# Kernel tuning notes

Measured on AMD Instinct MI355X. Metric: run time of the kernel, lower is better.

## Reference

```python
"""Hybrid streaming-encoder layer: parallel head groups (Hymba-style) mixing a
chunked gMLP spatial-gating mixer and DeepSeek-V3-style multi-head latent
attention, each branch widened with a SiLU gate path (Mamba-block style).

Input  x: (BATCH, SEQ, D_MODEL) float32
Output  : (BATCH, SEQ, D_MODEL) float32
All mixing is chunk-causal with CHUNK = 64 frames.
"""
import math
import jax, jax.numpy as jnp
from jax import lax
import numpy as np

D_MODEL = 1024
BATCH = 4
SEQ = 8192
DEPTH = 1

CHUNK = 64
Q_BLOCK = 128
EPS = 1e-6

MLA_HEADS = 8
QK_NOPE_DIM = 64
QK_ROPE_DIM = 32
V_HEAD_DIM = 128
Q_LORA_RANK = 384
KV_LORA_RANK = 256
MLA_WIDTH = MLA_HEADS * V_HEAD_DIM
ROPE_THETA = 10000.0

GMLP_GROUPS = 8
GMLP_GROUP_DIM = 128
GMLP_WIDTH = GMLP_GROUPS * GMLP_GROUP_DIM
SPATIAL_BLOCK = 128

D_MIX = MLA_WIDTH + GMLP_WIDTH

IN_SPLITS = (
    Q_LORA_RANK,
    KV_LORA_RANK,
    QK_ROPE_DIM,
    MLA_WIDTH,
    GMLP_WIDTH,
    GMLP_WIDTH,
    GMLP_WIDTH,
)
D_IN = sum(IN_SPLITS)


def rms_norm(x, g):
    xf = x.astype(jnp.float32)
    y = xf * lax.rsqrt(jnp.mean(xf * xf, axis=-1, keepdims=True) + EPS)
    return (y * g.astype(jnp.float32)).astype(x.dtype)


def layer_norm(x, g, b):
    xf = x.astype(jnp.float32)
    mu = jnp.mean(xf, axis=-1, keepdims=True)
    var = jnp.mean(jnp.square(xf - mu), axis=-1, keepdims=True)
    y = (xf - mu) * lax.rsqrt(var + EPS)
    return (y * g.astype(jnp.float32) + b.astype(jnp.float32)).astype(x.dtype)


def rope_tables(seq):
    pos = jnp.arange(seq, dtype=jnp.float32)
    inv_freq = ROPE_THETA ** (-jnp.arange(0, QK_ROPE_DIM, 2, dtype=jnp.float32) / QK_ROPE_DIM)
    ang = pos[:, None] * inv_freq[None, :]
    return jnp.cos(ang), jnp.sin(ang)


def apply_rope(x, cos, sin):
    xf = x.astype(jnp.float32)
    x1, x2 = jnp.split(xf, 2, axis=-1)
    out = jnp.concatenate([x1 * cos - x2 * sin, x1 * sin + x2 * cos], axis=-1)
    return out.astype(x.dtype)


def mla_branch(q_lat, kv_lat, k_rope_raw, q_norm_g, w_uq, kv_norm_g, w_ukv):
    """Multi-head latent attention with block-causal chunk mask.
    q_lat (B,S,Q_LORA_RANK), kv_lat (B,S,KV_LORA_RANK), k_rope_raw (B,S,R).
    Returns (B,S,MLA_WIDTH)."""
    b, s, _ = q_lat.shape
    cos, sin = rope_tables(s)
    q = jnp.einsum("bsr,rd->bsd", rms_norm(q_lat, q_norm_g), w_uq)
    q = q.reshape(b, s, MLA_HEADS, QK_NOPE_DIM + QK_ROPE_DIM)
    q_nope, q_rope = q[..., :QK_NOPE_DIM], q[..., QK_NOPE_DIM:]
    q_rope = apply_rope(q_rope, cos[None, :, None, :], sin[None, :, None, :])
    k_rope = apply_rope(k_rope_raw, cos[None], sin[None])
    kv = jnp.einsum("bsr,rd->bsd", rms_norm(kv_lat, kv_norm_g), w_ukv)
    kv = kv.reshape(b, s, MLA_HEADS, QK_NOPE_DIM + V_HEAD_DIM)
    k_nope, v = kv[..., :QK_NOPE_DIM], kv[..., QK_NOPE_DIM:]

    scale = 1.0 / math.sqrt(QK_NOPE_DIM + QK_ROPE_DIM)
    n_blocks = s // Q_BLOCK
    k_chunk = jnp.arange(s) // CHUNK
    qn_blocks = q_nope.reshape(b, n_blocks, Q_BLOCK, MLA_HEADS, QK_NOPE_DIM).transpose(1, 0, 2, 3, 4)
    qr_blocks = q_rope.reshape(b, n_blocks, Q_BLOCK, MLA_HEADS, QK_ROPE_DIM).transpose(1, 0, 2, 3, 4)
    starts = jnp.arange(n_blocks, dtype=jnp.int32) * Q_BLOCK

    def attend(args):
        qn, qr, start = args
        sc = (jnp.einsum("bqhd,bkhd->bhqk", qn, k_nope)
              + jnp.einsum("bqhr,bkr->bhqk", qr, k_rope)).astype(jnp.float32) * scale
        q_chunk = (start + jnp.arange(Q_BLOCK)) // CHUNK
        mask = k_chunk[None, :] <= q_chunk[:, None]
        sc = jnp.where(mask[None, None], sc, jnp.float32(-1e30))
        p = jax.nn.softmax(sc, axis=-1).astype(v.dtype)
        return jnp.einsum("bhqk,bkhd->bqhd", p, v)

    out = lax.map(attend, (qn_blocks, qr_blocks, starts))
    return out.transpose(1, 0, 2, 3, 4).reshape(b, s, MLA_WIDTH)


def gmlp_branch(u, v, ln_g, ln_b, w_spatial, b_spatial):
    """Chunked spatial gating unit: u * (W_s v + b) over blocks of 128
    positions, one masked 128x128 position-mixing matrix per channel group.
    u, v (B,S,GMLP_WIDTH) already GELU-activated. Returns (B,S,GMLP_WIDTH)."""
    b, s, _ = u.shape
    v = layer_norm(v, ln_g, ln_b)
    nc = s // SPATIAL_BLOCK
    v = v.reshape(b, nc, SPATIAL_BLOCK, GMLP_GROUPS, GMLP_GROUP_DIM)
    t_idx = jnp.arange(SPATIAL_BLOCK) // CHUNK
    mask = (t_idx[None, :] <= t_idx[:, None]).astype(w_spatial.dtype)
    ws = w_spatial * mask[None]
    mixed = jnp.einsum("gts,bcsgd->bctgd", ws, v) + b_spatial.T[None, None, :, :, None]
    return u * mixed.reshape(b, s, GMLP_WIDTH)


def setup_inputs(seed: int = 0) -> dict:
    key = jax.random.key(seed)
    ks = jax.random.split(key, 16)
    f32 = jnp.float32

    def normal(k, shape, scale):
        return jax.random.normal(k, shape, f32) * scale

    def gain(k, n):
        return 1.0 + 0.02 * jax.random.normal(k, (n,), f32)

    return {
        "x": jax.random.normal(ks[0], (BATCH, SEQ, D_MODEL), f32),
        "norm_in_g": gain(ks[1], D_MODEL),
        "w_in": normal(ks[2], (D_MODEL, D_IN), D_MODEL ** -0.5),
        "q_norm_g": gain(ks[3], Q_LORA_RANK),
        "w_uq": normal(ks[4], (Q_LORA_RANK, MLA_HEADS * (QK_NOPE_DIM + QK_ROPE_DIM)), Q_LORA_RANK ** -0.5),
        "kv_norm_g": gain(ks[5], KV_LORA_RANK),
        "w_ukv": normal(ks[6], (KV_LORA_RANK, MLA_HEADS * (QK_NOPE_DIM + V_HEAD_DIM)), KV_LORA_RANK ** -0.5),
        "gmlp_ln_g": gain(ks[7], GMLP_WIDTH),
        "gmlp_ln_b": normal(ks[8], (GMLP_WIDTH,), 0.02),
        "w_spatial": normal(ks[9], (GMLP_GROUPS, SPATIAL_BLOCK, SPATIAL_BLOCK), SPATIAL_BLOCK ** -0.5),
        "b_spatial": 1.0 + normal(ks[10], (GMLP_GROUPS, SPATIAL_BLOCK), 0.02),
        "out_norm_mla_g": gain(ks[11], MLA_WIDTH),
        "out_norm_gmlp_g": gain(ks[12], GMLP_WIDTH),
        "w_out": normal(ks[13], (D_MIX, D_MODEL), D_MIX ** -0.5),
        "final_norm_g": gain(ks[14], D_MODEL),
    }


def reference(x, norm_in_g, w_in, q_norm_g, w_uq, kv_norm_g, w_ukv,
              gmlp_ln_g, gmlp_ln_b, w_spatial, b_spatial,
              out_norm_mla_g, out_norm_gmlp_g, w_out, final_norm_g):
    h = x
    bounds = list(np.cumsum(IN_SPLITS)[:-1])
    for _ in range(DEPTH):
        y = rms_norm(h, norm_in_g)
        proj = jnp.einsum("bsd,de->bse", y, w_in)
        q_lat, kv_lat, k_rope, gate_mla, u, v, gate_gmlp = jnp.split(proj, bounds, axis=-1)

        o_mla = mla_branch(q_lat, kv_lat, k_rope, q_norm_g, w_uq, kv_norm_g, w_ukv)
        o_gmlp = gmlp_branch(jax.nn.gelu(u, approximate=False), jax.nn.gelu(v, approximate=False),
                             gmlp_ln_g, gmlp_ln_b, w_spatial, b_spatial)

        o_mla = rms_norm(o_mla, out_norm_mla_g) * jax.nn.silu(gate_mla)
        o_gmlp = rms_norm(o_gmlp, out_norm_gmlp_g) * jax.nn.silu(gate_gmlp)
        mixed = jnp.concatenate([o_mla, o_gmlp], axis=-1)
        h = h + jnp.einsum("bse,ed->bsd", mixed, w_out)
    return rms_norm(h, final_norm_g)
```

## Files before the change

kernel.hip:

```cpp
#include <hip/hip_runtime.h>
#include <hip/hip_cooperative_groups.h>
#include <cstdio>
#include <cstdint>
#include <cmath>
namespace pg8 {
#define PG8_LAS __attribute__((address_space(3)))
typedef unsigned short bf16_t;
typedef short bf16x8 __attribute__((ext_vector_type(8)));
typedef float f32x4 __attribute__((ext_vector_type(4)));
typedef unsigned u32x4 __attribute__((ext_vector_type(4)));
constexpr int BM = 256, BK = 64, HALF = 128, HTB = HALF * BK * 2  , STAGE_BYTES = 8 * HTB, NXCD = 8, WGM = 8;

__host__ __device__ __forceinline__ int lds_byte(int r, int c) { const int st = (r >> 4) * 2 + (c >> 5), rr = r & 15, cc = c & 31, ob = rr * 64 + cc * 2; return st * 1024 + (ob ^ (((ob >> 9) & 1) << 5)); }
__host__ __device__ __forceinline__ void stage_rc(int b, int& R, int& C) { const int st = b / 1024, sb = b % 1024, swz = sb ^ (((sb >> 9) & 1) << 5); R = (st >> 1) * 16 + swz / 64; C = (st & 1) * 32 + (swz % 64) / 2; }
__host__ __device__ __forceinline__ int perm32(int rho) { const int n = rho >> 4, i = rho & 15; return 8 * (i >> 2) + 4 * n + (i & 3); }

struct Unit { int pm, pn; };
struct Gemm { const bf16_t* A; const bf16_t* Bt; int M, N, K; };

struct StaticOrder {
    int nM, nN, nwg, G, c;
    __host__ __device__ void init(int M, int N, int G_, int c_) { nM = M / BM; nN = N / BM; nwg = nM * nN; G = G_; c = c_; }
    __host__ __device__ bool next(int i, Unit& u) const {
        const long L = (long)i * G + c; if (L >= nwg) return false;
// ... 323 lines not shown
#undef PG8_WAIT_L
#undef PG8_BAR
#undef PG8_SCHED
}
}
namespace att {
typedef unsigned short bf16;
using bf16x8 = __attribute__((ext_vector_type(8))) short;
using s16x4  = __attribute__((ext_vector_type(4))) short;
using f32x16 = __attribute__((ext_vector_type(16))) float;
using f32x4  = __attribute__((ext_vector_type(4))) float;
using u32x4  = __attribute__((ext_vector_type(4))) unsigned;
constexpr int NW = 8, QBLK = 32, KVBLK = 64;
constexpr int LDQ = 768, LDK = 768, LDV = 1024, LDA = 2048;
constexpr float SCALE = 0.10206207261596577f;
constexpr float THR = 8.f;
#ifndef ATT_SDEPTH
#define ATT_SDEPTH 2
#endif
constexpr int SDEPTH = ATT_SDEPTH;
constexpr int SHM_V = KVBLK * 128 * 2, SHM_K = KVBLK * 128 * 2, SHM_ATTN = 2 * SHM_V + 2 * SHM_K + NW * 64 * 4;
#define KSWZ(row, colB) ((row) * 256 + ((colB) ^ (((row) & 7) << 4)))
#define SBAR() __builtin_amdgcn_sched_barrier(0)
__device__ __forceinline__ int crow(int r, int hi) { return (r & 3) + 8 * (r >> 2) + 4 * hi; }
__device__ __forceinline__ unsigned cvtpk(float lo, float hi) { unsigned r; asm volatile("v_cvt_pk_bf16_f32 %0, %1, %2" : "=v"(r) : "v"(lo), "v"(hi)); return r; }
__device__ __forceinline__ float bf2f(bf16 v) { return __uint_as_float((unsigned)v << 16); }
__device__ __forceinline__ bf16 f2bf(float f) { return (bf16)(cvtpk(f, 0.f) & 0xffffu); }

__device__ __forceinline__ void partialSM(f32x16& p0, f32x16& p1, float& m_reg, float& mn, float& alpha) {
  constexpr float C = SCALE * 1.4426950408889634f;
  float pmax = p0[0]; for (int r = 1; r < 16; ++r) pmax = fmaxf(pmax, p0[r]); for (int r = 0; r < 16; ++r) pmax = fmaxf(pmax, p1[r]);
  { auto rr = __builtin_amdgcn_permlane32_swap(__float_as_uint(pmax), __float_as_uint(pmax), false, false);
    pmax = fmaxf(__uint_as_float(rr[0]), __uint_as_float(rr[1])); }
  if (__builtin_expect(__all(pmax - m_reg <= THR / SCALE), 1)) { mn = m_reg; alpha = 1.f; }
  else { mn = fmaxf(m_reg, pmax); alpha = __builtin_amdgcn_exp2f((m_reg - mn) * C); m_reg = mn; }
  float mnC = -mn * C;
  for (int r = 0; r < 16; ++r) p0[r] = fmaf(p0[r], C, mnC); for (int r = 0; r < 16; ++r) p1[r] = fmaf(p1[r], C, mnC);
  for (int r = 0; r < 16; ++r) p0[r] = __builtin_amdgcn_exp2f(p0[r]);
}
__device__ __forceinline__ void finishSM(f32x16& p0, f32x16& p1, float alpha, float& l_reg, bf16x8& pa0, bf16x8& pa1, bf16x8& pa2, bf16x8& pa3) {
  for (int r = 0; r < 16; ++r) p1[r] = __builtin_amdgcn_exp2f(p1[r]);
  float ps = 0; for (int r = 0; r < 16; ++r) ps += p0[r]; for (int r = 0; r < 16; ++r) ps += p1[r];
  { auto rr = __builtin_amdgcn_permlane32_swap(__float_as_uint(ps), __float_as_uint(ps), false, false);
    ps = __uint_as_float(rr[0]) + __uint_as_float(rr[1]); }
  l_reg = l_reg * alpha + ps;
#define PK4(P, BASE, OUT) do { unsigned a0 = cvtpk(P[BASE + 0], P[BASE + 1]), a1 = cvtpk(P[BASE + 2], P[BASE + 3]);   \
    unsigned b0 = cvtpk(P[BASE + 4], P[BASE + 5]), b1 = cvtpk(P[BASE + 6], P[BASE + 7]);                              \
    auto r0 = __builtin_amdgcn_permlane32_swap(a0, b0, false, false); auto r1 = __builtin_amdgcn_permlane32_swap(a1, b1, false, false); \
    u32x4 w = {r0[0], r1[0], r0[1], r1[1]}; OUT = *reinterpret_cast<bf16x8*>(&w); } while (0)
  PK4(p0, 0, pa0); PK4(p0, 8, pa1); PK4(p1, 0, pa2); PK4(p1, 8, pa3);
#undef PK4
}
__device__ __forceinline__ void qkt(f32x16& p0, f32x16& p1, const bf16* Ks, const bf16x8* qr, int r32, int hi) {
  p0 = f32x16{}; p1 = f32x16{};
#pragma unroll
  for (int d0 = 0; d0 < 6; ++d0) { int cb = (d0 * 16 + hi * 8) * 2;
    bf16x8 b0 = *reinterpret_cast<const bf16x8*>((const char*)Ks + KSWZ(r32, cb));
    bf16x8 b1 = *reinterpret_cast<const bf16x8*>((const char*)Ks + KSWZ(32 + r32, cb));
    p0 = __builtin_amdgcn_mfma_f32_32x32x16_bf16(b0, qr[d0], p0, 0, 0, 0);
    p1 = __builtin_amdgcn_mfma_f32_32x32x16_bf16(b1, qr[d0], p1, 0, 0, 0); }
}
__device__ __forceinline__ int v_st(int k, int c) { const int kk = (k & ~0xC) | ((k & 4) << 1) | ((k & 8) >> 1); return ((kk >> 3) * 4 + (c >> 5)) * 512 + ((kk & 7) * 32 + (c & 31)) * 2; }
__device__ __forceinline__ int v_rd_base(int lane) { return ((lane & 3) << 3) | (((lane >> 2) & 3) << 6) | (((lane >> 4) & 1) << 5) | (((lane >> 5) & 1) << 8); }
constexpr int v_rd_off(int d0, int ks, int half) { return d0 * 512 + ks * 4096 + half * 2048; }
template <int OFF> __device__ __forceinline__ s16x4 tr_read(int vb) {
  s16x4 r; asm volatile("ds_read_b64_tr_b16 %0, %1 offset:%2" : "=&v"(r) : "v"(vb), "i"(OFF) : "memory"); return r;
}
template <int D0> __device__ __forceinline__ void pv_one(f32x16& od, int vb, bf16x8 pa0, bf16x8 pa1, bf16x8 pa2, bf16x8 pa3) {
  const s16x4 l0 = tr_read<v_rd_off(D0, 0, 0)>(vb), h0 = tr_read<v_rd_off(D0, 0, 1)>(vb), l1 = tr_read<v_rd_off(D0, 1, 0)>(vb), h1 = tr_read<v_rd_off(D0, 1, 1)>(vb);
  const s16x4 l2 = tr_read<v_rd_off(D0, 2, 0)>(vb), h2 = tr_read<v_rd_off(D0, 2, 1)>(vb), l3 = tr_read<v_rd_off(D0, 3, 0)>(vb), h3 = tr_read<v_rd_off(D0, 3, 1)>(vb);
  asm volatile("s_waitcnt lgkmcnt(0)" ::: "memory"); SBAR();
#define PK(L, H) (bf16x8){L[0], L[1], L[2], L[3], H[0], H[1], H[2], H[3]}
  od = __builtin_amdgcn_mfma_f32_32x32x16_bf16(pa0, PK(l0, h0), od, 0, 0, 0);
  od = __builtin_amdgcn_mfma_f32_32x32x16_bf16(pa1, PK(l1, h1), od, 0, 0, 0);
  od = __builtin_amdgcn_mfma_f32_32x32x16_bf16(pa2, PK(l2, h2), od, 0, 0, 0);
  od = __builtin_amdgcn_mfma_f32_32x32x16_bf16(pa3, PK(l3, h3), od, 0, 0, 0);
#undef PK
}
__device__ __forceinline__ void pv_d0(f32x16* o, int vb, bf16x8 pa0, bf16x8 pa1, bf16x8 pa2, bf16x8 pa3) {
  pv_one<0>(o[0], vb, pa0, pa1, pa2, pa3); pv_one<1>(o[1], vb, pa0, pa1, pa2, pa3); pv_one<2>(o[2], vb, pa0, pa1, pa2, pa3); pv_one<3>(o[3], vb, pa0, pa1, pa2, pa3);
}

__device__ __forceinline__ void attn_unit(const bf16* __restrict__ Qb, const bf16* __restrict__ Kh, const bf16* __restrict__ Vh,
                                          bf16* Ab, float* ssq, int NT, char* lds) {
  const int tid = threadIdx.x, wid = tid >> 6, lane = tid & 63, r32 = lane & 31, hi = lane >> 5;
  const int wlim = NT - 4 + (wid >> 1);
  bf16* V_lds = (bf16*)lds; bf16* K_lds = (bf16*)(lds + 2 * SHM_V);
  float* ws = (float*)(lds + 2 * SHM_V + 2 * SHM_K) + wid * 64; float* li_l = ws; float* al_l = ws + 32;
  float m_reg = -1e30f, l_reg = 0; f32x16 o[4] = {}; bf16x8 qr[6];
  const bf16* Qw = Qb + (long)(wid * QBLK + r32) * LDQ + hi * 8;
#pragma unroll
  for (int d0 = 0; d0 < 6; ++d0) qr[d0] = *reinterpret_cast<const bf16x8*>(Qw + d0 * 16);
  const int sr = tid >> 4, sc = (tid & 15) * 8, vst0 = v_st(sr, sc), vst1 = v_st(32 + sr, sc);
  const int sck = sc < 96 ? sc : sc - 32;
  const int vb0 = (int)(uintptr_t)V_lds + v_rd_base(lane);
  struct { bf16x8 vs0, vs1, ks0, ks1; } sr_[SDEPTH];
  const unsigned kofs = (unsigned)(sr * LDK + sck) * 2u, vofs = (unsigned)(sr * LDV + sc) * 2u;
#define SLOAD(i, k0) do { const char* kb_ = (const char*)Kh + (size_t)(k0) * (LDK * 2); const char* vb_ = (const char*)Vh + (size_t)(k0) * (LDV * 2); \
    sr_[i].vs0 = *(const bf16x8*)(vb_ + vofs); sr_[i].vs1 = *(const bf16x8*)(vb_ + 32 * LDV * 2 + vofs); \
    sr_[i].ks0 = *(const bf16x8*)(kb_ + kofs); sr_[i].ks1 = *(const bf16x8*)(kb_ + 32 * LDK * 2 + kofs); } while (0)
#define SWRITE(b, i) do { *(bf16x8*)((char*)V_lds + (b) * SHM_V + vst0) = sr_[i].vs0;          \
    *(bf16x8*)((char*)V_lds + (b) * SHM_V + vst1) = sr_[i].vs1; int kc = sc * 2;               \
    *(bf16x8*)((char*)K_lds + (b) * SHM_K + KSWZ(sr, kc)) = sr_[i].ks0;                       \
    *(bf16x8*)((char*)K_lds + (b) * SHM_K + KSWZ(32 + sr, kc)) = sr_[i].ks1; } while (0)
#define SWAIT() do { if constexpr (SDEPTH == 2) asm volatile("s_waitcnt vmcnt(4)" ::: "memory"); else asm volatile("s_waitcnt vmcnt(0)" ::: "memory"); } while (0)
#define RESC(a) do { if (__any((a) < 1.f)) { if (hi == 0) al_l[r32] = (a); asm volatile("s_waitcnt lgkmcnt(0)" ::: "memory"); \
    for (int d = 0; d < 4; ++d) for (int r = 0; r < 16; ++r) o[d][r] *= al_l[crow(r, hi)]; } } while (0)
#ifdef EXP_NOMASK
#define TMASK(P0,P1,t) do{}while(0)
#else
#define TMASK(P0, P1, t) do { if ((t) > wlim) { for (int r = 0; r < 16; ++r) { P0[r] = -1e30f; P1[r] = -1e30f; } } } while (0)
#endif
  f32x16 pA0, pA1, pB0, pB1; float mnA, mnB, alA, alB; bf16x8 pa0, pa1, pa2, pa3;
  constexpr int SE = 0, SO = SDEPTH - 1;
  SLOAD(SE, 0); asm volatile("s_waitcnt vmcnt(0)" ::: "memory"); SWRITE(0, SE); __syncthreads();
  qkt(pA0, pA1, K_lds, qr, r32, hi); partialSM(pA0, pA1, m_reg, mnA, alA);
  SLOAD(SO, KVBLK); if constexpr (SDEPTH == 2) { if (2 < NT) SLOAD(SE, 2 * KVBLK); }
  SWAIT(); SWRITE(1, SO); __syncthreads();
  for (int j = 1; j + 1 < NT; j += 2) {
    SBAR(); qkt(pB0, pB1, (bf16*)((char*)K_lds + SHM_K), qr, r32, hi);
    finishSM(pA0, pA1, alA, l_reg, pa0, pa1, pa2, pa3); SBAR();
    SLOAD(SO, (j + SDEPTH) * KVBLK); SBAR();
    pv_d0(o, vb0, pa0, pa1, pa2, pa3); TMASK(pB0, pB1, j); partialSM(pB0, pB1, m_reg, mnB, alB);
    __syncthreads(); SWAIT(); SWRITE(0, SE);
    RESC(alB); __syncthreads();
    SBAR(); qkt(pA0, pA1, K_lds, qr, r32, hi);
    finishSM(pB0, pB1, alB, l_reg, pa0, pa1, pa2, pa3); SBAR();
    if (SDEPTH == 1 || j + 3 < NT) SLOAD(SE, (j + 1 + SDEPTH) * KVBLK); SBAR();
    pv_d0(o, vb0 + (int)SHM_V, pa0, pa1, pa2, pa3); TMASK(pA0, pA1, j + 1); partialSM(pA0, pA1, m_reg, mnA, alA);
    __syncthreads(); SWAIT(); SWRITE(1, SO);
    RESC(alA); __syncthreads();
  }
  SBAR(); qkt(pB0, pB1, (bf16*)((char*)K_lds + SHM_K), qr, r32, hi);
  finishSM(pA0, pA1, alA, l_reg, pa0, pa1, pa2, pa3); SBAR();
  pv_d0(o, vb0, pa0, pa1, pa2, pa3); TMASK(pB0, pB1, NT - 1); partialSM(pB0, pB1, m_reg, mnB, alB);
  __syncthreads(); RESC(alB);
  finishSM(pB0, pB1, alB, l_reg, pa0, pa1, pa2, pa3); SBAR();
  pv_d0(o, vb0 + (int)SHM_V, pa0, pa1, pa2, pa3);
  if (hi == 0) li_l[r32] = l_reg; asm volatile("s_waitcnt lgkmcnt(0)" ::: "memory");
  bf16* stg = (bf16*)(lds + SHM_ATTN + wid * 8704);
  {
    bf16* sp = stg + (4 * hi) * 136 + r32;
#pragma unroll
    for (int r = 0; r < 16; ++r) {
      const float rl = __builtin_amdgcn_rcpf(li_l[crow(r, hi)]);
#pragma unroll
      for (int d0 = 0; d0 < 4; ++d0) sp[((r & 3) + 8 * (r >> 2)) * 136 + d0 * 32] = f2bf(o[d0][r] * rl);
    }
  }
  asm volatile("s_waitcnt lgkmcnt(0)" ::: "memory");
  {
    const int rr = lane >> 4, ch = lane & 15;
    bf16* Aw = Ab + (long)(wid * QBLK + rr) * LDA + ch * 8; float* sw = ssq + (long)(wid * QBLK + rr) * 8;
#pragma unroll
    for (int i = 0; i < 8; ++i) {
      const u32x4 ov = *(const u32x4*)(stg + (i * 4 + rr) * 136 + ch * 8);
      bf16* gp = Aw + (long)(i * 4) * LDA; const u32x4 gv = *(const u32x4*)gp;
      float ss = 0.f; u32x4 w;
#pragma unroll
      for (int k = 0; k < 4; ++k) {
        const float a = __uint_as_float(ov[k] << 16), b = __uint_as_float(ov[k] & 0xffff0000u);
        const float ga = __uint_as_float(gv[k] << 16), gb = __uint_as_float(gv[k] & 0xffff0000u);
        ss += a * a + b * b; w[k] = cvtpk(a * ga, b * gb);
      }
      *(u32x4*)gp = w;
      ss += __shfl_xor(ss, 1); ss += __shfl_xor(ss, 2); ss += __shfl_xor(ss, 4); ss += __shfl_xor(ss, 8);
      if (ch == 0) sw[(long)(i * 4) * 8] = ss;
    }
  }
  asm volatile("s_waitcnt lgkmcnt(0)" ::: "memory");
#undef SLOAD
#undef SWRITE
#undef SWAIT
#undef RESC
#undef TMASK
}

__device__ __forceinline__ void gmlp_unit(int R0, const bf16* __restrict__ Vg, const bf16* __restrict__ Ug, const bf16* __restrict__ WSP, const float* __restrict__ bsp,
                                          const float* __restrict__ lng, const float* __restrict__ lnb, bf16* A, float* ssq, char* lds) {
  const int tid = threadIdx.x, wid = tid >> 6, lane = tid & 63, r32 = lane & 31, hi = lane >> 5;
  char* Vt = lds;
  float* st = (float*)(lds + 2 * SHM_V);
  for (int rr = 0; rr < 16; ++rr) {
    const int s = wid * 16 + rr; const bf16* p = Vg + (long)(R0 + s) * 1024 + lane * 8;
    const bf16x8 a = *(const bf16x8*)p, b = *(const bf16x8*)(p + 512);
    float x[16]; float sum = 0.f;
#pragma unroll
    for (int k = 0; k < 8; ++k) { x[k] = bf2f((bf16)a[k]); x[8 + k] = bf2f((bf16)b[k]); }
#pragma unroll
    for (int k = 0; k < 16; ++k) sum += x[k];
#pragma unroll
    for (int of = 1; of < 64; of <<= 1) sum += __shfl_xor(sum, of);
    const float mu = sum * (1.0f / 1024.0f); float q = 0.f;
#pragma unroll
    for (int k = 0; k < 16; ++k) { const float d = x[k] - mu; q += d * d; }
#pragma unroll
    for (int of = 1; of < 64; of <<= 1) q += __shfl_xor(q, of);
    if (lane == 0) { st[s] = mu; st[128 + s] = __builtin_amdgcn_rsqf(q * (1.0f / 1024.0f) + 1e-6f); }
  }
  __syncthreads();
  const int sr = tid >> 4, sc = (tid & 15) * 8;
  const int tb = wid & 3, dh = wid >> 2;
  const int vb0 = (int)(uintptr_t)Vt + v_rd_base(lane);
  float ssr[16];
#pragma unroll
  for (int r = 0; r < 16; ++r) ssr[r] = 0.f;
  for (int g = 0; g < 8; ++g) {
    { const f32x4 g0 = *(const f32x4*)(lng + g * 128 + sc), g1 = *(const f32x4*)(lng + g * 128 + sc + 4), b0 = *(const f32x4*)(lnb + g * 128 + sc), b1 = *(const f32x4*)(lnb + g * 128 + sc + 4);
#pragma unroll
      for (int q4 = 0; q4 < 4; ++q4) {
        const int s = q4 * 32 + sr; const float mu = st[s], rs = st[128 + s];
        const bf16x8 a = *(const bf16x8*)(Vg + (long)(R0 + s) * 1024 + g * 128 + sc);
        float y[8];
#pragma unroll
        for (int k = 0; k < 4; ++k) { y[k] = (bf2f((bf16)a[k]) - mu) * rs * g0[k] + b0[k]; y[4 + k] = (bf2f((bf16)a[4 + k]) - mu) * rs * g1[k] + b1[k]; }
        u32x4 w = {cvtpk(y[0], y[1]), cvtpk(y[2], y[3]), cvtpk(y[4], y[5]), cvtpk(y[6], y[7])};
        *(u32x4*)(Vt + (s >> 6) * SHM_V + v_st(s & 63, sc)) = w;
      } }
    __syncthreads();
    f32x16 o[2] = {};
    const int ntile = (tb >= 2) ? 2 : 1;
    for (int tile = 0; tile < ntile; ++tile) {
      const bf16* wp = WSP + ((long)(g * 128 + tb * 32 + r32)) * 128 + tile * 64 + 8 * hi;
      const bf16x8 pa0 = *(const bf16x8*)(wp), pa1 = *(const bf16x8*)(wp + 16), pa2 = *(const bf16x8*)(wp + 32), pa3 = *(const bf16x8*)(wp + 48);
      const int vb = vb0 + tile * SHM_V;
      if (dh == 0) { pv_one<0>(o[0], vb, pa0, pa1, pa2, pa3); pv_one<1>(o[1], vb, pa0, pa1, pa2, pa3); }
      else         { pv_one<2>(o[0], vb, pa0, pa1, pa2, pa3); pv_one<3>(o[1], vb, pa0, pa1, pa2, pa3); }
    }
#pragma unroll
    for (int r = 0; r < 16; ++r) {
      const int t = tb * 32 + crow(r, hi); const long row = R0 + t; const float bias = bsp[g * 128 + t];
#pragma unroll
      for (int dd = 0; dd < 2; ++dd) {
        const int c = g * 128 + (2 * dh + dd) * 32 + r32;
        const float res = bf2f(Ug[row * 1024 + c]) * (o[dd][r] + bias);
        ssr[r] += res * res;
        bf16* p = A + row * LDA + 1024 + c; *p = f2bf(res * bf2f(*p));
      }
    }
    __syncthreads();
  }
#pragma unroll
  for (int r = 0; r < 16; ++r) {
    float ss = ssr[r];
    ss += __shfl_xor(ss, 1); ss += __shfl_xor(ss, 2); ss += __shfl_xor(ss, 4); ss += __shfl_xor(ss, 8); ss += __shfl_xor(ss, 16);
    if (r32 == 0) ssq[(long)(R0 + tb * 32 + crow(r, hi)) * 2 + dh] = ss;
  }
}
#undef KSWZ
#undef SBAR
}
namespace cg = cooperative_groups;
#define LAS __attribute__((address_space(3)))
typedef unsigned short bf16;
typedef unsigned v4u __attribute__((ext_vector_type(4)));
typedef float f32x4 __attribute__((ext_vector_type(4)));
constexpr int NWAVES = 8;
constexpr int BATCH = 4, SEQ = 8192, DM = 1024, M = BATCH * SEQ;
constexpr int NPAD = 4864;
constexpr float EPS = 1e-6f;
constexpr size_t MiB = 1u << 20;
constexpr size_t WS_WIN = 0, WS_WUQ = 10 * MiB, WS_WUKV = 11 * MiB, WS_WOUT = 12 * MiB, WS_WSP = 16 * MiB, WS_ROPE = 17 * MiB;
constexpr size_t WS_RSX = 18 * MiB, WS_RSQ = WS_RSX + 128 * 1024, WS_RSKV = WS_RSQ + 128 * 1024;
constexpr size_t WS_SSQM = 19 * MiB, WS_SSQG = 20 * MiB, WS_HSQ = 21 * MiB;
constexpr size_t WS_XB = 32 * MiB, WS_Q = 32 * MiB;
constexpr size_t WS_QLAT = 96 * MiB, WS_KVLAT = 120 * MiB, WS_U = 136 * MiB, WS_V = 200 * MiB, WS_AMIX = 264 * MiB, WS_K = 392 * MiB, WS_VV = 440 * MiB, WS_END = 504 * MiB;
constexpr int RING_BYTES = 131072, TAB_OFF = RING_BYTES, LDS_BYTES = 147456;

__constant__ float INVF[16] = {1.0f, 0.5623413251903491f, 0.31622776601683794f, 0.1778279410038923f, 0.1f, 0.05623413251903491f, 0.03162277660168379f, 0.01778279410038923f,
                               0.01f, 0.005623413251903491f, 0.003162277660168379f, 0.001778279410038923f, 0.001f, 0.0005623413251903491f, 0.00031622776601683794f, 0.0001778279410038923f};

#define LDS_WAIT() asm volatile("s_waitcnt lgkmcnt(0)" ::: "memory")
__device__ __forceinline__ unsigned pk2(float lo, float hi) { return pg8::cvt_pk_bf16(lo, hi); }
__device__ __forceinline__ float wave_sum(float v) {
#pragma unroll
    for (int o = 1; o < 64; o <<= 1) v += __shfl_xor(v, o);
    return v;
}
__device__ __forceinline__ void transpose_item(const float* W, int N, int K, bf16* WT, int dst_row, int k0, int n0, const float* g1, const float* g2, int ksplit, LAS float* scr, int lane) {
#pragma unroll 8
    for (int i = 0; i < 32; ++i) { const int kk = 2 * i + (lane >> 5), k = k0 + kk; const float gk = (k < ksplit) ? g1[k] : g2[k - ksplit];
        scr[kk * 33 + (lane & 31)] = W[(size_t)k * N + n0 + (lane & 31)] * gk; }
    LDS_WAIT(); asm volatile("" ::: "memory");
    const int c = lane & 7;
#pragma unroll
    for (int j = 0; j < 4; ++j) { const int n = (lane >> 3) + 8 * j; const LAS float* s = scr + (8 * c) * 33 + n;
        v4u o; o.x = pk2(s[0 * 33], s[1 * 33]); o.y = pk2(s[2 * 33], s[3 * 33]); o.z = pk2(s[4 * 33], s[5 * 33]); o.w = pk2(s[6 * 33], s[7 * 33]);
        *(v4u*)(WT + (size_t)(dst_row + n) * K + k0 + 8 * c) = o; }
    LDS_WAIT(); asm volatile("" ::: "memory");
}

struct Args { const float* in[15]; float* out; unsigned char* ws; int ph_lo, ph_hi; };

__global__ void __launch_bounds__(NWAVES * 64, 2) fwd_kernel(Args args) {
    extern __shared__ __attribute__((aligned(16))) unsigned char lds[];
    LAS unsigned char* ldsl = (LAS unsigned char*)lds;
    const int tid = threadIdx.x, lane = tid & 63, wave = __builtin_amdgcn_readfirstlane(tid >> 6);
    const int G = gridDim.x, bx = blockIdx.x;
    const int vcu = (G % 8 == 0) ? (bx % 8) * (G / 8) + bx / 8 : bx;
    const int gw = vcu * NWAVES + wave, NGW = G * NWAVES;
    unsigned char* ws = args.ws;
    const float* x = args.in[0]; const float* norm_in_g = args.in[1]; const float* w_in = args.in[2]; const float* q_norm_g = args.in[3]; const float* w_uq = args.in[4];
    const float* kv_norm_g = args.in[5]; const float* w_ukv = args.in[6]; const float* ln_g = args.in[7]; const float* ln_b = args.in[8]; const float* w_sp = args.in[9];
    const float* b_sp = args.in[10]; const float* on_mla_g = args.in[11]; const float* on_gmlp_g = args.in[12]; const float* w_out = args.in[13]; const float* fin_g = args.in[14];
    bf16* WIN = (bf16*)(ws + WS_WIN); bf16* WUQ = (bf16*)(ws + WS_WUQ); bf16* WUKV = (bf16*)(ws + WS_WUKV); bf16* WOUT = (bf16*)(ws + WS_WOUT); bf16* WSP = (bf16*)(ws + WS_WSP);
    float* ROPE = (float*)(ws + WS_ROPE); float* RSX = (float*)(ws + WS_RSX); float* RSQ = (float*)(ws + WS_RSQ); float* RSKV = (float*)(ws + WS_RSKV);
    float* SSQM = (float*)(ws + WS_SSQM); float* SSQG = (float*)(ws + WS_SSQG); float* HSQ = (float*)(ws + WS_HSQ);
    bf16* XB = (bf16*)(ws + WS_XB); bf16* QB_ = (bf16*)(ws + WS_Q); bf16* QLAT = (bf16*)(ws + WS_QLAT); bf16* KVLAT = (bf16*)(ws + WS_KVLAT);
    bf16* UB = (bf16*)(ws + WS_U); bf16* VB = (bf16*)(ws + WS_V); bf16* AMIX = (bf16*)(ws + WS_AMIX); bf16* KB = (bf16*)(ws + WS_K); bf16* VV = (bf16*)(ws + WS_VV);
    const int lo = args.ph_lo, hi = args.ph_hi;
#ifndef PHASE_MASK
#define PHASE_MASK 0x7f
#endif
#define IN(k) (lo <= (k) && (k) < hi)
#define SEAM(k) do { if (IN(k) && IN((k) + 1)) { cg::this_grid().sync(); } } while (0)

    if (((PHASE_MASK >> 0) & 1) && IN(0)) {
        LAS float* scr = (LAS float*)(ldsl + wave * 16384);
        constexpr int I_IN = 16 * 149, I_UQ = 6 * 24, I_UKV = 4 * 48, I_OUT = 32 * 32, NITEMS = I_IN + I_UQ + I_UKV + I_OUT;
        for (int it = gw; it < NITEMS; it += NGW) {
            int r = it;
            if (r < I_IN) { const int kb = r / 149, nb = r % 149, n0 = nb * 32; transpose_item(w_in, 4768, 1024, WIN, n0 + (n0 >= 672 ? 96 : 0), kb * 64, n0, norm_in_g, norm_in_g, 1 << 30, scr, lane); continue; } r -= I_IN;
            if (r < I_UQ) { const int kb = r / 24, nb = r % 24; transpose_item(w_uq, 768, 384, WUQ, nb * 32, kb * 64, nb * 32, q_norm_g, q_norm_g, 1 << 30, scr, lane); continue; } r -= I_UQ;
            if (r < I_UKV) { const int kb = r / 48, nb = r % 48; transpose_item(w_ukv, 1536, 256, WUKV, nb * 32, kb * 64, nb * 32, kv_norm_g, kv_norm_g, 1 << 30, scr, lane); continue; } r -= I_UKV;
            { const int kb = r / 32, nb = r % 32; transpose_item(w_out, 1024, 2048, WOUT, nb * 32, kb * 64, nb * 32, on_mla_g, on_gmlp_g, 1024, scr, lane); }
        }
        const int gt = vcu * (NWAVES * 64) + tid, NGT = G * NWAVES * 64;
        for (int i = gt; i < 96 * 1024 / 8; i += NGT) *(v4u*)(WIN + (size_t)672 * 1024 + (size_t)i * 8) = (v4u){0u, 0u, 0u, 0u};
        for (int i = gt; i < 8 * 128 * 128 / 8; i += NGT) {
            const int e = i * 8, s0 = e & 127, t = (e >> 7) & 127; const bool keep = (s0 >> 6) <= (t >> 6);
            const f32x4 a = *(const f32x4*)(w_sp + e), b = *(const f32x4*)(w_sp + e + 4);
            v4u o = {pk2(a[0], a[1]), pk2(a[2], a[3]), pk2(b[0], b[1]), pk2(b[2], b[3])}; if (!keep) o = (v4u){0u, 0u, 0u, 0u};
            *(v4u*)(WSP + e) = o;
        }
        for (int i = gt; i < SEQ * 16; i += NGT) {
            const int pos = i >> 4, fi = i & 15; const float ang = (float)pos * INVF[fi];
            const double rev = (double)ang * 0.15915494309189535; const float fr = (float)(rev - floor(rev));
            ROPE[2 * i] = __builtin_amdgcn_cosf(fr); ROPE[2 * i + 1] = __builtin_amdgcn_sinf(fr);
        }
        for (int m = gw; m < M; m += NGW) {
            const f32x4* xr = (const f32x4*)(x + (size_t)m * DM) + lane; f32x4 v[4]; float s = 0.f;
#pragma unroll
            for (int j = 0; j < 4; ++j) { v[j] = xr[64 * j]; s += (v[j][0] * v[j][0] + v[j][1] * v[j][1]) + (v[j][2] * v[j][2] + v[j][3] * v[j][3]); }
            s = wave_sum(s);
            unsigned long long* o8 = (unsigned long long*)(XB + (size_t)m * DM) + lane;
#pragma unroll
            for (int j = 0; j < 4; ++j) o8[64 * j] = (unsigned long long)pk2(v[j][0], v[j][1]) | ((unsigned long long)pk2(v[j][2], v[j][3]) << 32);
            if (lane == 0) RSX[m] = __builtin_amdgcn_rsqf(s * (1.0f / DM) + EPS);
        }
        __syncthreads();
    }
    SEAM(0);
    if (((PHASE_MASK >> 1) & 1) && IN(1)) {
        pg8::Gemm g{XB, WIN, M, NPAD, DM}; pg8::StaticOrder S; S.init(M, NPAD, G, bx);
        pg8::EpiProj E{RSX, QLAT, KVLAT, KB, AMIX, UB, VB, ROPE};
        pg8::gemm_phase<pg8::EpiProj, pg8::StaticOrder, true, true>(ldsl, g, S, E);
    }
    SEAM(1);
    if (((PHASE_MASK >> 2) & 1) && IN(2)) {
        for (int m = gw; m < M; m += NGW) {
            const unsigned* pq = (const unsigned*)(QLAT + (size_t)m * 384) + lane * 3; float s = 0.f;
#pragma unroll
            for (int j = 0; j < 3; ++j) { const unsigned w = pq[j]; const float a = __uint_as_float(w << 16), b = __uint_as_float(w & 0xffff0000u); s += a * a + b * b; }
            const unsigned* pk = (const unsigned*)(KVLAT + (size_t)m * 256) + lane * 2; float s2 = 0.f;
#pragma unroll
            for (int j = 0; j < 2; ++j) { const unsigned w = pk[j]; const float a = __uint_as_float(w << 16), b = __uint_as_float(w & 0xffff0000u); s2 += a * a + b * b; }
            s = wave_sum(s); s2 = wave_sum(s2);
            if (lane == 0) { RSQ[m] = __builtin_amdgcn_rsqf(s * (1.0f / 384.0f) + EPS); RSKV[m] = __builtin_amdgcn_rsqf(s2 * (1.0f / 256.0f) + EPS); }
        }
    }
    SEAM(2);
    if (((PHASE_MASK >> 3) & 1) && IN(3)) {
#ifndef EXP_NOQ
        { int kq = 384; asm volatile("" : "+s"(kq)); pg8::Gemm g{QLAT, WUQ, M, 768, kq}; pg8::StaticOrder S; S.init(M, 768, G, bx); pg8::EpiQ E{RSQ, QB_, ROPE};
          pg8::gemm_phase<pg8::EpiQ, pg8::StaticOrder, true, true>(ldsl, g, S, E); }
#endif
#ifndef EXP_NOKV
        { int kk = 256; asm volatile("" : "+s"(kk)); pg8::Gemm g{KVLAT, WUKV, M, 1536, kk}; pg8::StaticOrder S; S.init(M, 1536, G, bx); pg8::EpiKV E{RSKV, KB, VV};
          pg8::gemm_phase<pg8::EpiKV, pg8::StaticOrder, true, true>(ldsl, g, S, E); }
#endif
#ifndef EXP_NOGMLP
        __syncthreads();
        for (int un = vcu; un < M / 128; un += G)
            att::gmlp_unit(un * 128, VB, UB, WSP, b_sp, ln_g, ln_b, AMIX, SSQG, (char*)lds);
#endif
    }
    SEAM(3);
    if (((PHASE_MASK >> 4) & 1) && IN(4)) {
        for (int un = vcu; un < 1024; un += G) {
            const int v = un & 255, i = un >> 8, s = v & 7, bh = v >> 3; const int qb = (i == 0) ? s : (i == 1) ? 15 - s : (i == 2) ? 16 + s : 31 - s;
            const int b = bh >> 3, h = bh & 7; const size_t r0 = (size_t)b * SEQ, q0 = r0 + (size_t)qb * 256;
            att::attn_unit(QB_ + q0 * 768 + h * 96, KB + r0 * 768 + h * 96, VV + r0 * 1024 + h * 128, AMIX + q0 * 2048 + h * 128, SSQM + q0 * 8 + h, 4 * qb + 4, (char*)lds);
            __syncthreads();
        }
    }
    SEAM(4);
    if (((PHASE_MASK >> 5) & 1) && IN(5)) {
        pg8::Gemm g{AMIX, WOUT, M, DM, 2048}; pg8::StaticOrder S; S.init(M, DM, G, bx);
        pg8::EpiOut E{x, args.out, SSQM, SSQG, HSQ, (LAS float*)(ldsl + TAB_OFF)};
        pg8::gemm_phase<pg8::EpiOut, pg8::StaticOrder, true, true>(ldsl, g, S, E);
    }
    SEAM(5);
    if (((PHASE_MASK >> 6) & 1) && IN(6)) {
        for (int m = gw; m < M; m += NGW) {
            float s = (lane < 16) ? HSQ[(size_t)m * 16 + lane] : 0.f; s = wave_sum(s);
            const float rstd = __builtin_amdgcn_rsqf(s * (1.0f / DM) + EPS);
            f32x4* orow = (f32x4*)(args.out + (size_t)m * DM) + lane; const f32x4* gp = (const f32x4*)fin_g + lane;
#pragma unroll
            for (int j = 0; j < 4; ++j) orow[64 * j] = orow[64 * j] * rstd * gp[64 * j];
        }
    }
#undef IN
#undef SEAM
}

#ifndef N_LAUNCHES
#define N_LAUNCHES 1
#endif
extern "C" void kernel_launch(void* const* d_in, const int* in_sizes, int n_in, void* d_out, int out_size, void* d_ws, size_t ws_size, hipStream_t stream) {
    static int grid = 0;
    if (grid == 0) {
        if (n_in != 15 || out_size != M * DM || ws_size < WS_END) { fprintf(stderr, "kernel_launch: unexpected shapes (n_in %d out %d ws %zu)\n", n_in, out_size, ws_size); grid = -1; return; }
        int dev = 0, cus = 0, per_cu = 0;
        hipGetDevice(&dev); hipDeviceGetAttribute(&cus, hipDeviceAttributeMultiprocessorCount, dev);
        if (hipFuncSetAttribute((const void*)fwd_kernel, hipFuncAttributeMaxDynamicSharedMemorySize, LDS_BYTES) != hipSuccess) { fprintf(stderr, "kernel_launch: hipFuncSetAttribute failed\n"); grid = -1; return; }
        if (hipOccupancyMaxActiveBlocksPerMultiprocessor(&per_cu, (const void*)fwd_kernel, NWAVES * 64, LDS_BYTES) != hipSuccess || per_cu < 1) { fprintf(stderr, "kernel_launch: occupancy query says %d\n", per_cu); per_cu = 1; }
        (void)hipGetLastError();
        grid = cus * (per_cu > 1 ? 1 : per_cu);
        if (grid % 8 != 0 || grid <= 0) { fprintf(stderr, "kernel_launch: odd grid %d\n", grid); }
    }
    if (grid < 0) return;
    Args a{};
    for (int i = 0; i < 15; ++i) a.in[i] = (const float*)d_in[i];
    a.out = (float*)d_out; a.ws = (unsigned char*)d_ws;
    if (N_LAUNCHES == 1) {
        a.ph_lo = 0; a.ph_hi = 7; void* kargs[] = {&a};
        hipError_t e = hipLaunchCooperativeKernel((const void*)fwd_kernel, dim3(grid), dim3(NWAVES * 64), kargs, LDS_BYTES, stream);
        if (e != hipSuccess) fprintf(stderr, "cooperative launch failed: %s (grid %d)\n", hipGetErrorString(e), grid);
    } else {
        for (int p = 0; p < 7; ++p) { a.ph_lo = p; a.ph_hi = p + 1; hipLaunchKernelGGL(fwd_kernel, dim3(grid), dim3(NWAVES * 64), LDS_BYTES, stream, a); }
    }
}
```

Before: 1.651 ms.

## Precompute gMLP layernorm stats upstream and restructure gMLP gating epilogue with prefetch

The per-row layernorm mean and rstd for the gMLP V input move out of gmlp_unit into the earlier row-statistics pass and are stored in new workspace buffers, so the gMLP unit no longer re-reads V in a separate stats loop. The gMLP unit now register-prefetches the next group's V, U, gate and spatial weights, and stages the spatial-mix result through LDS so the gating and sum-of-squares run with coalesced vector loads and stores instead of scalar scattered accesses. The per-row sum of squares is now fully reduced into one slot, with the second slot zeroed. Dry-run flags and probe macros are also added for timing experiments; they are off by default. The prefetching raises register pressure.

```diff
diff --git a/kernel.hip b/kernel.hip
--- a/kernel.hip
+++ b/kernel.hip
@@ -429,7 +429,7 @@
 }
 
 __device__ __forceinline__ void attn_unit(const bf16* __restrict__ Qb, const bf16* __restrict__ Kh, const bf16* __restrict__ Vh,
-                                          bf16* Ab, float* ssq, int NT, char* lds) {
+                                          bf16* Ab, float* ssq, int NT, char* lds, int dry = 0) {
   const int tid = threadIdx.x, wid = tid >> 6, lane = tid & 63, r32 = lane & 31, hi = lane >> 5;
   const int wlim = NT - 4 + (wid >> 1);
   bf16* V_lds = (bf16*)lds; bf16* K_lds = (bf16*)(lds + 2 * SHM_V);
@@ -510,9 +510,9 @@
         const float ga = __uint_as_float(gv[k] << 16), gb = __uint_as_float(gv[k] & 0xffff0000u);
         ss += a * a + b * b; w[k] = cvtpk(a * ga, b * gb);
       }
-      *(u32x4*)gp = w;
+      if (!dry) *(u32x4*)gp = w;
       ss += __shfl_xor(ss, 1); ss += __shfl_xor(ss, 2); ss += __shfl_xor(ss, 4); ss += __shfl_xor(ss, 8);
-      if (ch == 0) sw[(long)(i * 4) * 8] = ss;
+      if (ch == 0 && !dry) sw[(long)(i * 4) * 8] = ss;
     }
   }
   asm volatile("s_waitcnt lgkmcnt(0)" ::: "memory");
@@ -523,76 +523,74 @@
 #undef TMASK
 }
 
+constexpr int GST = 132;
 __device__ __forceinline__ void gmlp_unit(int R0, const bf16* __restrict__ Vg, const bf16* __restrict__ Ug, const bf16* __restrict__ WSP, const float* __restrict__ bsp,
-                                          const float* __restrict__ lng, const float* __restrict__ lnb, bf16* A, float* ssq, char* lds) {
+                                          const float* __restrict__ lng, const float* __restrict__ lnb, const float* __restrict__ lnmu, const float* __restrict__ lnrs,
+                                          bf16* A, float* ssq, char* lds, int dry = 0) {
   const int tid = threadIdx.x, wid = tid >> 6, lane = tid & 63, r32 = lane & 31, hi = lane >> 5;
   char* Vt = lds;
-  float* st = (float*)(lds + 2 * SHM_V);
-  for (int rr = 0; rr < 16; ++rr) {
-    const int s = wid * 16 + rr; const bf16* p = Vg + (long)(R0 + s) * 1024 + lane * 8;
-    const bf16x8 a = *(const bf16x8*)p, b = *(const bf16x8*)(p + 512);
-    float x[16]; float sum = 0.f;
-#pragma unroll
-    for (int k = 0; k < 8; ++k) { x[k] = bf2f((bf16)a[k]); x[8 + k] = bf2f((bf16)b[k]); }
-#pragma unroll
-    for (int k = 0; k < 16; ++k) sum += x[k];
-#pragma unroll
-    for (int of = 1; of < 64; of <<= 1) sum += __shfl_xor(sum, of);
-    const float mu = sum * (1.0f / 1024.0f); float q = 0.f;
-#pragma unroll
-    for (int k = 0; k < 16; ++k) { const float d = x[k] - mu; q += d * d; }
-#pragma unroll
-    for (int of = 1; of < 64; of <<= 1) q += __shfl_xor(q, of);
-    if (lane == 0) { st[s] = mu; st[128 + s] = __builtin_amdgcn_rsqf(q * (1.0f / 1024.0f) + 1e-6f); }
-  }
-  __syncthreads();
+  float* stg = (float*)(lds + 2 * SHM_V);
   const int sr = tid >> 4, sc = (tid & 15) * 8;
   const int tb = wid & 3, dh = wid >> 2;
   const int vb0 = (int)(uintptr_t)Vt + v_rd_base(lane);
-  float ssr[16];
-#pragma unroll
-  for (int r = 0; r < 16; ++r) ssr[r] = 0.f;
+  float mu[4], rs[4], ss[4];
+#pragma unroll
+  for (int q = 0; q < 4; ++q) { mu[q] = lnmu[R0 + q * 32 + sr]; rs[q] = lnrs[R0 + q * 32 + sr]; ss[q] = 0.f; }
+  const char* vbase = (const char*)(Vg + (size_t)R0 * 1024); const char* ubase = (const char*)(Ug + (size_t)R0 * 1024); char* abase = (char*)(A + (size_t)R0 * LDA + 1024);
+  const unsigned vofs = (unsigned)(sr * 1024 + sc) * 2u, aofs = (unsigned)(sr * LDA + sc) * 2u;
+  const bf16* wbase = WSP + (size_t)(tb * 32 + r32) * 128 + 8 * hi;
+  const int ntile = (tb >= 2) ? 2 : 1;
+  bf16x8 vreg[4], ureg[4], greg[4], wf[2][4];
+#define GLOADV(g) do { _Pragma("unroll") for (int q = 0; q < 4; ++q) vreg[q] = *(const bf16x8*)(vbase + (size_t)(q * 32) * 2048 + (g) * 256 + vofs); } while (0)
+#define GLOADU(g) do { _Pragma("unroll") for (int q = 0; q < 4; ++q) { ureg[q] = *(const bf16x8*)(ubase + (size_t)(q * 32) * 2048 + (g) * 256 + vofs); \
+      greg[q] = *(const bf16x8*)(abase + (size_t)(q * 32) * (LDA * 2) + (g) * 256 + aofs); } \
+    _Pragma("unroll") for (int t_ = 0; t_ < 2; ++t_) _Pragma("unroll") for (int k_ = 0; k_ < 4; ++k_) wf[t_][k_] = *(const bf16x8*)(wbase + (size_t)(g) * 16384 + t_ * 64 + k_ * 16); } while (0)
+  GLOADV(0); GLOADU(0);
   for (int g = 0; g < 8; ++g) {
     { const f32x4 g0 = *(const f32x4*)(lng + g * 128 + sc), g1 = *(const f32x4*)(lng + g * 128 + sc + 4), b0 = *(const f32x4*)(lnb + g * 128 + sc), b1 = *(const f32x4*)(lnb + g * 128 + sc + 4);
 #pragma unroll
-      for (int q4 = 0; q4 < 4; ++q4) {
-        const int s = q4 * 32 + sr; const float mu = st[s], rs = st[128 + s];
-        const bf16x8 a = *(const bf16x8*)(Vg + (long)(R0 + s) * 1024 + g * 128 + sc);
+      for (int q = 0; q < 4; ++q) {
+        const int s = q * 32 + sr; const bf16x8 a = vreg[q]; const float m_ = mu[q], r_ = rs[q];
         float y[8];
 #pragma unroll
-        for (int k = 0; k < 4; ++k) { y[k] = (bf2f((bf16)a[k]) - mu) * rs * g0[k] + b0[k]; y[4 + k] = (bf2f((bf16)a[4 + k]) - mu) * rs * g1[k] + b1[k]; }
+        for (int k = 0; k < 4; ++k) { y[k] = (bf2f((bf16)a[k]) - m_) * r_ * g0[k] + b0[k]; y[4 + k] = (bf2f((bf16)a[4 + k]) - m_) * r_ * g1[k] + b1[k]; }
         u32x4 w = {cvtpk(y[0], y[1]), cvtpk(y[2], y[3]), cvtpk(y[4], y[5]), cvtpk(y[6], y[7])};
         *(u32x4*)(Vt + (s >> 6) * SHM_V + v_st(s & 63, sc)) = w;
       } }
+    if (g < 7) GLOADV(g + 1);
     __syncthreads();
     f32x16 o[2] = {};
-    const int ntile = (tb >= 2) ? 2 : 1;
     for (int tile = 0; tile < ntile; ++tile) {
-      const bf16* wp = WSP + ((long)(g * 128 + tb * 32 + r32)) * 128 + tile * 64 + 8 * hi;
-      const bf16x8 pa0 = *(const bf16x8*)(wp), pa1 = *(const bf16x8*)(wp + 16), pa2 = *(const bf16x8*)(wp + 32), pa3 = *(const bf16x8*)(wp + 48);
       const int vb = vb0 + tile * SHM_V;
-      if (dh == 0) { pv_one<0>(o[0], vb, pa0, pa1, pa2, pa3); pv_one<1>(o[1], vb, pa0, pa1, pa2, pa3); }
-      else         { pv_one<2>(o[0], vb, pa0, pa1, pa2, pa3); pv_one<3>(o[1], vb, pa0, pa1, pa2, pa3); }
-    }
-#pragma unroll
-    for (int r = 0; r < 16; ++r) {
-      const int t = tb * 32 + crow(r, hi); const long row = R0 + t; const float bias = bsp[g * 128 + t];
-#pragma unroll
-      for (int dd = 0; dd < 2; ++dd) {
-        const int c = g * 128 + (2 * dh + dd) * 32 + r32;
-        const float res = bf2f(Ug[row * 1024 + c]) * (o[dd][r] + bias);
-        ssr[r] += res * res;
-        bf16* p = A + row * LDA + 1024 + c; *p = f2bf(res * bf2f(*p));
-      }
-    }
+      if (dh == 0) { pv_one<0>(o[0], vb, wf[tile][0], wf[tile][1], wf[tile][2], wf[tile][3]); pv_one<1>(o[1], vb, wf[tile][0], wf[tile][1], wf[tile][2], wf[tile][3]); }
+      else         { pv_one<2>(o[0], vb, wf[tile][0], wf[tile][1], wf[tile][2], wf[tile][3]); pv_one<3>(o[1], vb, wf[tile][0], wf[tile][1], wf[tile][2], wf[tile][3]); }
+    }
+    { float* sp = stg + (tb * 32 + 4 * hi) * GST + dh * 64 + r32; const float* bp = bsp + g * 128 + tb * 32 + 4 * hi;
+#pragma unroll
+      for (int r = 0; r < 16; ++r) { const int tr = (r & 3) + 8 * (r >> 2); const float bias = bp[tr]; sp[tr * GST] = o[0][r] + bias; sp[tr * GST + 32] = o[1][r] + bias; } }
     __syncthreads();
+#pragma unroll
+    for (int q = 0; q < 4; ++q) {
+      const float* mp = stg + (q * 32 + sr) * GST + sc; const f32x4 m0 = *(const f32x4*)mp, m1 = *(const f32x4*)(mp + 4);
+      const bf16x8 uu = ureg[q], gg = greg[q]; float res[8];
+#pragma unroll
+      for (int k = 0; k < 4; ++k) { res[k] = bf2f((bf16)uu[k]) * m0[k]; res[4 + k] = bf2f((bf16)uu[4 + k]) * m1[k]; }
+#pragma unroll
+      for (int k = 0; k < 8; ++k) ss[q] += res[k] * res[k];
+      u32x4 w = {cvtpk(res[0] * bf2f((bf16)gg[0]), res[1] * bf2f((bf16)gg[1])), cvtpk(res[2] * bf2f((bf16)gg[2]), res[3] * bf2f((bf16)gg[3])),
+                 cvtpk(res[4] * bf2f((bf16)gg[4]), res[5] * bf2f((bf16)gg[5])), cvtpk(res[6] * bf2f((bf16)gg[6]), res[7] * bf2f((bf16)gg[7]))};
+      if (!dry) *(u32x4*)(abase + (size_t)(q * 32) * (LDA * 2) + g * 256 + aofs) = w;
+    }
+    if (g < 7) GLOADU(g + 1);
   }
 #pragma unroll
-  for (int r = 0; r < 16; ++r) {
-    float ss = ssr[r];
-    ss += __shfl_xor(ss, 1); ss += __shfl_xor(ss, 2); ss += __shfl_xor(ss, 4); ss += __shfl_xor(ss, 8); ss += __shfl_xor(ss, 16);
-    if (r32 == 0) ssq[(long)(R0 + tb * 32 + crow(r, hi)) * 2 + dh] = ss;
+  for (int q = 0; q < 4; ++q) {
+    float v = ss[q]; v += __shfl_xor(v, 1); v += __shfl_xor(v, 2); v += __shfl_xor(v, 4); v += __shfl_xor(v, 8);
+    if ((tid & 15) == 0 && !dry) { ssq[(size_t)(R0 + q * 32 + sr) * 2] = v; ssq[(size_t)(R0 + q * 32 + sr) * 2 + 1] = 0.f; }
   }
+  __syncthreads();
+#undef GLOADV
+#undef GLOADU
 }
 #undef KSWZ
 #undef SBAR
@@ -609,6 +607,7 @@
 constexpr size_t MiB = 1u << 20;
 constexpr size_t WS_WIN = 0, WS_WUQ = 10 * MiB, WS_WUKV = 11 * MiB, WS_WOUT = 12 * MiB, WS_WSP = 16 * MiB, WS_ROPE = 17 * MiB;
 constexpr size_t WS_RSX = 18 * MiB, WS_RSQ = WS_RSX + 128 * 1024, WS_RSKV = WS_RSQ + 128 * 1024;
+constexpr size_t WS_LNMU = WS_RSKV + 128 * 1024, WS_LNRS = WS_LNMU + 128 * 1024;
 constexpr size_t WS_SSQM = 19 * MiB, WS_SSQG = 20 * MiB, WS_HSQ = 21 * MiB;
 constexpr size_t WS_XB = 32 * MiB, WS_Q = 32 * MiB;
 constexpr size_t WS_QLAT = 96 * MiB, WS_KVLAT = 120 * MiB, WS_U = 136 * MiB, WS_V = 200 * MiB, WS_AMIX = 264 * MiB, WS_K = 392 * MiB, WS_VV = 440 * MiB, WS_END = 504 * MiB;
@@ -637,7 +636,7 @@
     LDS_WAIT(); asm volatile("" ::: "memory");
 }
 
-struct Args { const float* in[15]; float* out; unsigned char* ws; int ph_lo, ph_hi; };
+struct Args { const float* in[15]; float* out; unsigned char* ws; int ph_lo, ph_hi, dry, pad; };
 
 __global__ void __launch_bounds__(NWAVES * 64, 2) fwd_kernel(Args args) {
     extern __shared__ __attribute__((aligned(16))) unsigned char lds[];
@@ -652,10 +651,14 @@
     const float* b_sp = args.in[10]; const float* on_mla_g = args.in[11]; const float* on_gmlp_g = args.in[12]; const float* w_out = args.in[13]; const float* fin_g = args.in[14];
     bf16* WIN = (bf16*)(ws + WS_WIN); bf16* WUQ = (bf16*)(ws + WS_WUQ); bf16* WUKV = (bf16*)(ws + WS_WUKV); bf16* WOUT = (bf16*)(ws + WS_WOUT); bf16* WSP = (bf16*)(ws + WS_WSP);
     float* ROPE = (float*)(ws + WS_ROPE); float* RSX = (float*)(ws + WS_RSX); float* RSQ = (float*)(ws + WS_RSQ); float* RSKV = (float*)(ws + WS_RSKV);
+    float* LNMU = (float*)(ws + WS_LNMU); float* LNRS = (float*)(ws + WS_LNRS);
     float* SSQM = (float*)(ws + WS_SSQM); float* SSQG = (float*)(ws + WS_SSQG); float* HSQ = (float*)(ws + WS_HSQ);
     bf16* XB = (bf16*)(ws + WS_XB); bf16* QB_ = (bf16*)(ws + WS_Q); bf16* QLAT = (bf16*)(ws + WS_QLAT); bf16* KVLAT = (bf16*)(ws + WS_KVLAT);
     bf16* UB = (bf16*)(ws + WS_U); bf16* VB = (bf16*)(ws + WS_V); bf16* AMIX = (bf16*)(ws + WS_AMIX); bf16* KB = (bf16*)(ws + WS_K); bf16* VV = (bf16*)(ws + WS_VV);
-    const int lo = args.ph_lo, hi = args.ph_hi;
+    const int lo = args.ph_lo, hi = args.ph_hi, dry = args.dry;
+#ifndef PROBE_REP
+#define PROBE_REP 0
+#endif
 #ifndef PHASE_MASK
 #define PHASE_MASK 0x7f
 #endif
@@ -714,6 +717,17 @@
             for (int j = 0; j < 2; ++j) { const unsigned w = pk[j]; const float a = __uint_as_float(w << 16), b = __uint_as_float(w & 0xffff0000u); s2 += a * a + b * b; }
             s = wave_sum(s); s2 = wave_sum(s2);
             if (lane == 0) { RSQ[m] = __builtin_amdgcn_rsqf(s * (1.0f / 384.0f) + EPS); RSKV[m] = __builtin_amdgcn_rsqf(s2 * (1.0f / 256.0f) + EPS); }
+            const att::bf16x8 va = *(const att::bf16x8*)(VB + (size_t)m * 1024 + lane * 8), vb = *(const att::bf16x8*)(VB + (size_t)m * 1024 + 512 + lane * 8);
+            float xv[16]; float sum = 0.f;
+#pragma unroll
+            for (int k = 0; k < 8; ++k) { xv[k] = att::bf2f((bf16)va[k]); xv[8 + k] = att::bf2f((bf16)vb[k]); }
+#pragma unroll
+            for (int k = 0; k < 16; ++k) sum += xv[k];
+            const float mean = wave_sum(sum) * (1.0f / 1024.0f); float qd = 0.f;
+#pragma unroll
+            for (int k = 0; k < 16; ++k) { const float d = xv[k] - mean; qd += d * d; }
+            qd = wave_sum(qd);
+            if (lane == 0) { LNMU[m] = mean; LNRS[m] = __builtin_amdgcn_rsqf(qd * (1.0f / 1024.0f) + EPS); }
         }
     }
     SEAM(2);
@@ -729,7 +743,7 @@
 #ifndef EXP_NOGMLP
         __syncthreads();
         for (int un = vcu; un < M / 128; un += G)
-            att::gmlp_unit(un * 128, VB, UB, WSP, b_sp, ln_g, ln_b, AMIX, SSQG, (char*)lds);
+            att::gmlp_unit(un * 128, VB, UB, WSP, b_sp, ln_g, ln_b, LNMU, LNRS, AMIX, SSQG, (char*)lds, dry);
 #endif
     }
     SEAM(3);
@@ -737,7 +751,7 @@
         for (int un = vcu; un < 1024; un += G) {
             const int v = un & 255, i = un >> 8, s = v & 7, bh = v >> 3; const int qb = (i == 0) ? s : (i == 1) ? 15 - s : (i == 2) ? 16 + s : 31 - s;
             const int b = bh >> 3, h = bh & 7; const size_t r0 = (size_t)b * SEQ, q0 = r0 + (size_t)qb * 256;
-            att::attn_unit(QB_ + q0 * 768 + h * 96, KB + r0 * 768 + h * 96, VV + r0 * 1024 + h * 128, AMIX + q0 * 2048 + h * 128, SSQM + q0 * 8 + h, 4 * qb + 4, (char*)lds);
+            att::attn_unit(QB_ + q0 * 768 + h * 96, KB + r0 * 768 + h * 96, VV + r0 * 1024 + h * 128, AMIX + q0 * 2048 + h * 128, SSQM + q0 * 8 + h, 4 * qb + 4, (char*)lds, dry);
             __syncthreads();
         }
     }
@@ -785,6 +799,10 @@
         hipError_t e = hipLaunchCooperativeKernel((const void*)fwd_kernel, dim3(grid), dim3(NWAVES * 64), kargs, LDS_BYTES, stream);
         if (e != hipSuccess) fprintf(stderr, "cooperative launch failed: %s (grid %d)\n", hipGetErrorString(e), grid);
     } else {
-        for (int p = 0; p < 7; ++p) { a.ph_lo = p; a.ph_hi = p + 1; hipLaunchKernelGGL(fwd_kernel, dim3(grid), dim3(NWAVES * 64), LDS_BYTES, stream, a); }
-    }
-}
+        for (int p = 0; p < 7; ++p) {
+#ifdef PROBE_EXTRA
+            if (p == PROBE_EXTRA) { a.ph_lo = p; a.ph_hi = p + 1; a.dry = 1; hipLaunchKernelGGL(fwd_kernel, dim3(grid), dim3(NWAVES * 64), LDS_BYTES, stream, a); a.dry = 0; }
+#endif
+            a.ph_lo = p; a.ph_hi = p + 1; hipLaunchKernelGGL(fwd_kernel, dim3(grid), dim3(NWAVES * 64), LDS_BYTES, stream, a); }
+    }
+}
```

Result: faster. 1.519 ms (-8.0%).
